# Optimization experiments

Measured on AMD Instinct MI355X. Metric: run time of the kernel, lower is better.

Reference implementation:

```python
"""Hybrid decoder trunk: 4 layers of a macaron hybrid block.

Input  x: (BATCH, SEQ, D_MODEL) float32 residual stream.
Output  : (BATCH, SEQ, D_MODEL) final-RMSNorm-ed residual stream.

Every layer l:
  x += 1/2 * SwiGLU_a(RMSNorm(x))                      (macaron half-step FFN)
  x += Mixer_l(RMSNorm(x))
  x += 1/2 * SwiGLU_b(RMSNorm(x))                      (macaron half-step FFN)
Even l: Mixer = one combined input projection -> [A: sliding-window GQA with
        learned sinks + ALiBi | B: HGRN2 chunkwise gated linear recurrence]
        -> concat head groups -> one output projection.
Odd  l: Mixer = S5 complex-diagonal state space (64 groups of 16 channels,
        64 complex states per group, ZOH, associative scan) + D skip -> GELU -> GLU.
"""
import math
import jax, jax.numpy as jnp
from jax import lax
import numpy as np

D_MODEL = 1024
BATCH = 4
SEQ = 8192
DEPTH = 4

D_FF = 2816
EPS = 1e-6
A_HEADS = 8
A_KV_HEADS = 2
A_HEAD_DIM = 64
WINDOW = 128
B_HEADS = 4
B_KEY_DIM = 128
B_VAL_DIM = 128
B_CHUNK = 32
S5_GROUP = 16
S5_GROUPS = D_MODEL // S5_GROUP
S5_STATE = 64
S5_DT_MIN = 1e-3
S5_DT_MAX = 1e-1

A_Q_W = A_HEADS * A_HEAD_DIM
A_KV_W = A_KV_HEADS * A_HEAD_DIM
B_W = B_HEADS * B_KEY_DIM
MIX_SPLITS = (A_Q_W, A_Q_W + A_KV_W, A_Q_W + 2 * A_KV_W, A_Q_W + 2 * A_KV_W + B_W, A_Q_W + 2 * A_KV_W + 2 * B_W, A_Q_W + 2 * A_KV_W + 3 * B_W)
MIX_IN = A_Q_W + 2 * A_KV_W + 4 * B_W
MIX_OUT = A_Q_W + B_HEADS * B_VAL_DIM
N_EVEN = (DEPTH + 1) // 2
N_ODD = DEPTH // 2


def _rmsnorm(x, g):
    x32 = x.astype(jnp.float32)
    y = x32 * lax.rsqrt(jnp.mean(x32 * x32, axis=-1, keepdims=True) + EPS)
    return (y * g.astype(jnp.float32)).astype(x.dtype)


def _swiglu(h, w_in, w_out):
    gate, up = jnp.split(h @ w_in, 2, axis=-1)
    return (jax.nn.silu(gate) * up) @ w_out


def _alibi_slopes():
    s = 2.0 ** (-8.0 * np.arange(1, A_HEADS + 1) / A_HEADS)
    return jnp.asarray(s, dtype=jnp.float32).reshape(A_KV_HEADS, A_HEADS // A_KV_HEADS)


def _sliding_window_gqa(q, k, v, sinks):
    b, l, _ = q.shape
    nb = l // WINDOW
    grp = A_HEADS // A_KV_HEADS
    qb = q.reshape(b, nb, WINDOW, A_KV_HEADS, grp, A_HEAD_DIM)
    kb = k.reshape(b, nb, WINDOW, A_KV_HEADS, A_HEAD_DIM)
    vb = v.reshape(b, nb, WINDOW, A_KV_HEADS, A_HEAD_DIM)
    pad = ((0, 0), (1, 0), (0, 0), (0, 0), (0, 0))
    kw = jnp.concatenate([jnp.pad(kb[:, :-1], pad), kb], axis=2)
    vw = jnp.concatenate([jnp.pad(vb[:, :-1], pad), vb], axis=2)
    s = jnp.einsum('bnqhgd,bnkhd->bnhgqk', qb, kw, preferred_element_type=jnp.float32) * (A_HEAD_DIM ** -0.5)
    qpos = jnp.arange(WINDOW) + WINDOW
    kpos = jnp.arange(2 * WINDOW)
    dist_i = qpos[:, None] - kpos[None, :]
    in_band = (dist_i >= 0) & (dist_i < WINDOW)
    has_prev = (jnp.arange(nb)[:, None, None] > 0) | (kpos[None, None, :] >= WINDOW)
    mask = in_band[None] & has_prev
    dist = dist_i.astype(jnp.float32)
    s = s - _alibi_slopes()[:, :, None, None] * dist
    s = jnp.where(mask[None, :, None, None], s, -jnp.inf)
    sink = sinks.astype(jnp.float32).reshape(A_KV_HEADS, grp)[None, None, :, :, None, None]
    m = jnp.maximum(jnp.max(s, axis=-1, keepdims=True), sink)
    p = jnp.exp(s - m)
    denom = jnp.sum(p, axis=-1, keepdims=True) + jnp.exp(sink - m)
    o = jnp.einsum('bnhgqk,bnkhd->bnhgqd', p / denom, vw.astype(jnp.float32))
    o = o.transpose(0, 1, 4, 2, 3, 5).reshape(b, l, A_Q_W)
    return o.astype(q.dtype)


def _hgrn2(q, f_logit, i_val, g, lb):
    b, l, _ = q.shape
    nc = l // B_CHUNK

    def heads(t):
        return t.astype(jnp.float32).reshape(b, nc, B_CHUNK, B_HEADS, -1).transpose(0, 3, 1, 2, 4)

    lbh = lb.astype(jnp.float32).reshape(B_HEADS, 1, 1, B_KEY_DIM)
    f = lbh + (1.0 - lbh) * jax.nn.sigmoid(heads(f_logit))
    k = 1.0 - f
    qh = jax.nn.silu(heads(q))
    vh = heads(i_val)
    cum = jnp.cumsum(jnp.log(f), axis=3)
    q_dec = qh * jnp.exp(cum)
    k_inv = k * jnp.exp(-cum)
    k_end = k * jnp.exp(cum[:, :, :, -1:] - cum)
    causal = jnp.tril(jnp.ones((B_CHUNK, B_CHUNK), dtype=bool))
    scores = jnp.where(causal, jnp.einsum('bhnqd,bhnkd->bhnqk', q_dec, k_inv), 0.0)
    o = jnp.einsum('bhnqk,bhnkv->bhnqv', scores, vh)
    chunk_decay = jnp.exp(cum[:, :, :, -1])
    chunk_kv = jnp.einsum('bhnkd,bhnkv->bhndv', k_end, vh)

    def step(state, inp):
        dec, kv = inp
        return dec[..., None] * state + kv, state

    s0 = jnp.zeros((b, B_HEADS, B_KEY_DIM, B_VAL_DIM), jnp.float32)
    _, s_start = lax.scan(step, s0, (jnp.moveaxis(chunk_decay, 2, 0), jnp.moveaxis(chunk_kv, 2, 0)))
    o = o + jnp.einsum('bhnqd,nbhdv->bhnqv', q_dec, s_start)
    o = o.transpose(0, 2, 3, 1, 4).reshape(b, l, B_HEADS, B_VAL_DIM)
    o = o * lax.rsqrt(jnp.mean(o * o, axis=-1, keepdims=True) + EPS)
    gate = jax.nn.silu(g.astype(jnp.float32)).reshape(b, l, B_HEADS, B_VAL_DIM)
    return (o * gate).reshape(b, l, B_HEADS * B_VAL_DIM).astype(q.dtype)


def _complex_linear_combine(e1, e2):
    ar1, ai1, br1, bi1 = e1
    ar2, ai2, br2, bi2 = e2
    ar = ar2 * ar1 - ai2 * ai1
    ai = ar2 * ai1 + ai2 * ar1
    br = ar2 * br1 - ai2 * bi1 + br2
    bi = ar2 * bi1 + ai2 * br1 + bi2
    return (ar, ai, br, bi)


def _s5(u, a_re, a_im, log_step, b_re, b_im, c_re, c_im, d_skip):
    b, l, _ = u.shape
    u32 = u.astype(jnp.float32)
    lam_r = a_re.astype(jnp.float32)
    lam_i = a_im.astype(jnp.float32)
    step = jnp.exp(log_step.astype(jnp.float32))[:, None]
    mag = jnp.exp(step * lam_r)
    ab_r = mag * jnp.cos(step * lam_i)
    ab_i = mag * jnp.sin(step * lam_i)
    den = lam_r * lam_r + lam_i * lam_i
    coef_r = ((ab_r - 1.0) * lam_r + ab_i * lam_i) / den
    coef_i = (ab_i * lam_r - (ab_r - 1.0) * lam_i) / den
    br = b_re.astype(jnp.float32)
    bi = b_im.astype(jnp.float32)
    bb_r = coef_r[..., None] * br - coef_i[..., None] * bi
    bb_i = coef_r[..., None] * bi + coef_i[..., None] * br
    ug = u32.reshape(b, l, S5_GROUPS, S5_GROUP)
    bu_r = jnp.einsum('blgc,gpc->blgp', ug, bb_r)
    bu_i = jnp.einsum('blgc,gpc->blgp', ug, bb_i)
    a_shape = (1, l, S5_GROUPS, S5_STATE)
    ar = jnp.broadcast_to(ab_r[None, None], a_shape)
    ai = jnp.broadcast_to(ab_i[None, None], a_shape)
    _, _, xr, xi = lax.associative_scan(_complex_linear_combine, (ar, ai, bu_r, bu_i), axis=1)
    y = jnp.einsum('blgp,gcp->blgc', xr, c_re.astype(jnp.float32)) - jnp.einsum('blgp,gcp->blgc', xi, c_im.astype(jnp.float32))
    return y.reshape(b, l, D_MODEL) + d_skip.astype(jnp.float32) * u32


def setup_inputs(seed: int = 0) -> dict:
    key = jax.random.key(seed)
    ks = jax.random.split(key, 18)
    f32 = jnp.float32

    def nrm(k, shape, scale):
        return jax.random.normal(k, shape, f32) * scale

    n = jnp.arange(S5_STATE, dtype=f32)
    return {
        'x': nrm(ks[0], (BATCH, SEQ, D_MODEL), 1.0),
        'norm_g': 1.0 + nrm(ks[1], (DEPTH, 3, D_MODEL), 0.02),
        'ffn_w_in': nrm(ks[2], (DEPTH, 2, D_MODEL, 2 * D_FF), D_MODEL ** -0.5),
        'ffn_w_out': nrm(ks[3], (DEPTH, 2, D_FF, D_MODEL), D_FF ** -0.5),
        'mix_w_in': nrm(ks[4], (N_EVEN, D_MODEL, MIX_IN), D_MODEL ** -0.5),
        'attn_sinks': nrm(ks[5], (N_EVEN, A_HEADS), 0.5),
        'hgrn_lb': nrm(ks[6], (N_EVEN, B_HEADS * B_KEY_DIM), 0.1),
        'mix_w_out': nrm(ks[7], (N_EVEN, MIX_OUT, D_MODEL), MIX_OUT ** -0.5),
        's5_a_re': -0.5 + nrm(ks[8], (N_ODD, S5_GROUPS, S5_STATE), 0.01),
        's5_a_im': math.pi * n + nrm(ks[9], (N_ODD, S5_GROUPS, S5_STATE), 0.01),
        's5_log_step': jax.random.uniform(ks[10], (N_ODD, S5_GROUPS), f32, math.log(S5_DT_MIN), math.log(S5_DT_MAX)),
        's5_b_re': nrm(ks[11], (N_ODD, S5_GROUPS, S5_STATE, S5_GROUP), (2 * S5_GROUP) ** -0.5),
        's5_b_im': nrm(ks[12], (N_ODD, S5_GROUPS, S5_STATE, S5_GROUP), (2 * S5_GROUP) ** -0.5),
        's5_c_re': nrm(ks[13], (N_ODD, S5_GROUPS, S5_GROUP, S5_STATE), S5_STATE ** -0.5),
        's5_c_im': nrm(ks[14], (N_ODD, S5_GROUPS, S5_GROUP, S5_STATE), S5_STATE ** -0.5),
        's5_d': nrm(ks[15], (N_ODD, D_MODEL), 1.0),
        's5_w_glu': nrm(ks[16], (N_ODD, D_MODEL, 2 * D_MODEL), D_MODEL ** -0.5),
        'final_g': 1.0 + nrm(ks[17], (D_MODEL,), 0.02),
    }


def reference(x, norm_g, ffn_w_in, ffn_w_out, mix_w_in, attn_sinks, hgrn_lb, mix_w_out, s5_a_re, s5_a_im, s5_log_step, s5_b_re, s5_b_im, s5_c_re, s5_c_im, s5_d, s5_w_glu, final_g):
    lb_p = jax.nn.softmax(hgrn_lb.astype(jnp.float32), axis=0)
    lb_all = jnp.cumsum(lb_p, axis=0) - lb_p[0]
    for layer in range(DEPTH):
        x = x + 0.5 * _swiglu(_rmsnorm(x, norm_g[layer, 0]), ffn_w_in[layer, 0], ffn_w_out[layer, 0])
        h = _rmsnorm(x, norm_g[layer, 1])
        if layer % 2 == 0:
            e = layer // 2
            q_a, k_a, v_a, q_b, f_b, i_b, g_b = jnp.split(h @ mix_w_in[e], MIX_SPLITS, axis=-1)
            attn = _sliding_window_gqa(q_a, k_a, v_a, attn_sinks[e])
            rec = _hgrn2(q_b, f_b, i_b, g_b, lb_all[e])
            mix = jnp.concatenate([attn, rec], axis=-1) @ mix_w_out[e]
        else:
            o = layer // 2
            y = _s5(h, s5_a_re[o], s5_a_im[o], s5_log_step[o], s5_b_re[o], s5_b_im[o], s5_c_re[o], s5_c_im[o], s5_d[o])
            y = jax.nn.gelu(y).astype(x.dtype)
            val, gate = jnp.split(y @ s5_w_glu[o], 2, axis=-1)
            mix = val * jax.nn.sigmoid(gate)
        x = x + mix.astype(x.dtype)
        x = x + 0.5 * _swiglu(_rmsnorm(x, norm_g[layer, 2]), ffn_w_in[layer, 1], ffn_w_out[layer, 1])
    return _rmsnorm(x, final_g)
```

## Files before the change

### kernel.hip

```cpp
#include <hip/hip_runtime.h>
#include <hip/hip_cooperative_groups.h>
#include <cstdio>
#include <cstdint>
namespace cg = cooperative_groups;

#define LAS __attribute__((address_space(3)))
typedef unsigned short bf16_t;
typedef short bf16x8 __attribute__((ext_vector_type(8)));
typedef float f32x4 __attribute__((ext_vector_type(4)));
typedef float f32x2 __attribute__((ext_vector_type(2)));
typedef unsigned u32x4 __attribute__((ext_vector_type(4)));
typedef unsigned u32x2 __attribute__((ext_vector_type(2)));

constexpr int BATCH = 4, SEQ = 8192, DM = 1024, DEPTH = 4, DFF = 2816;
constexpr int M = BATCH * SEQ;
constexpr int MIXIN = 2816;
constexpr float EPS = 1e-6f;
constexpr int NWAVES = 8;

constexpr size_t SZ_WFFN_IN = (size_t)2 * DFF * DM * 2;
constexpr size_t SZ_WFFN_OUT = (size_t)DM * DFF * 2;
constexpr size_t SZ_WMIX_IN = (size_t)MIXIN * DM * 2;
constexpr size_t SZ_WMIX_OUT = (size_t)DM * DM * 2;
constexpr size_t SZ_WGLU = (size_t)2 * DM * DM * 2;
constexpr size_t WS_WFFN_IN = 0;
constexpr size_t WS_WFFN_OUT = WS_WFFN_IN + 8 * SZ_WFFN_IN;
constexpr size_t WS_WMIX_IN = WS_WFFN_OUT + 8 * SZ_WFFN_OUT;
constexpr size_t WS_WMIX_OUT = WS_WMIX_IN + 2 * SZ_WMIX_IN;
constexpr size_t WS_WGLU = WS_WMIX_OUT + 2 * SZ_WMIX_OUT;
constexpr size_t WS_XB = WS_WGLU + 2 * SZ_WGLU;
constexpr size_t WS_ACT = WS_XB + (size_t)M * DM * 2;
constexpr size_t WS_CAT = WS_ACT + (size_t)M * DFF * 2;
constexpr size_t WS_SSQ = WS_CAT + (size_t)M * DM * 2;
constexpr size_t WS_F = WS_SSQ + (size_t)M * 32 * 4;
constexpr size_t WS_QS = WS_F + (size_t)M * 512 * 4;
constexpr size_t WS_OB = WS_QS + (size_t)M * 512 * 4;
constexpr int HNS = 16, HSEG = SEQ / HNS;
constexpr size_t WS_HS = WS_OB + (size_t)M * 512 * 4;
constexpr size_t WS_HD = WS_HS + (size_t)256 * 512 * 32 * 4;
constexpr size_t WS_CTL = WS_HD + (size_t)256 * 512 * 8 * 4;
constexpr size_t CTL_BYTES = 16384;
constexpr size_t WS_END = WS_CTL + CTL_BYTES;

constexpr int RING_BYTES = 131072;
constexpr int TBL_OFF = RING_BYTES;
constexpr int MISC_OFF = RING_BYTES + 12288;
constexpr int LDS_BYTES = 147456;

__device__ __forceinline__ int otid() { int t = threadIdx.x; asm volatile("" : "+v"(t)); return t; }
__device__ __forceinline__ int obid() { int b = blockIdx.x; asm volatile("" : "+s"(b)); return b; }
template <class T> __device__ __forceinline__ T* optr(T* p) { asm volatile("" : "+s"(p)); return p; }
typedef __bf16 bf16x2_t __attribute__((ext_vector_type(2)));
__device__ __forceinline__ unsigned cvt_pk_bf16(float lo, float hi) { const f32x2 v = {lo, hi}; const bf16x2_t b = __builtin_convertvector(v, bf16x2_t); return __builtin_bit_cast(unsigned, b); }
__device__ __forceinline__ float bf2f(unsigned short h) { return __uint_as_float(((unsigned)h) << 16); }
__device__ __forceinline__ float bflo(unsigned w) { return __uint_as_float(w << 16); }
__device__ __forceinline__ float bfhi(unsigned w) { return __uint_as_float(w & 0xffff0000u); }
__device__ __forceinline__ float fast_rcp(float x) { return __builtin_amdgcn_rcpf(x); }
__device__ __forceinline__ float sigmoidf_(float x) { return fast_rcp(1.f + __expf(-x)); }
__device__ __forceinline__ float siluf_(float x) { return x * sigmoidf_(x); }
__device__ __forceinline__ float wave_sum(float v) {
#pragma unroll
    for (int o = 1; o < 64; o <<= 1) v += __shfl_xor(v, o);
    return v;
}
__device__ __forceinline__ void store16_wt(void* p, u32x4 v) { asm volatile("global_store_dwordx4 %0, %1, off sc1" :: "v"(p), "v"(v) : "memory"); }
__device__ __forceinline__ float gelu_tanh(float v) {
    const float u = 0.7978845608028654f * (v + 0.044715f * v * v * v);
    const float t = 1.f - 2.f * fast_rcp(1.f + __expf(2.f * u));
    return 0.5f * v * (1.f + t);
}

struct RsRegs { f32x4 v[4]; };
namespace pg8 {
constexpr int BM = 256, BK = 64, HALF = 128, HTB = HALF * BK * 2, STAGE_BYTES = 8 * HTB, NXCD = 8, WGM = 8;
__device__ __forceinline__ int lds_byte(int r, int c) { const int st = (r >> 4) * 2 + (c >> 5), rr = r & 15, cc = c & 31, ob = rr * 64 + cc * 2; return st * 1024 + (ob ^ (((ob >> 9) & 1) << 5)); }
__device__ __forceinline__ void stage_rc(int b, int& R, int& C) { const int st = b / 1024, sb = b % 1024, swz = sb ^ (((sb >> 9) & 1) << 5); R = (st >> 1) * 16 + swz / 64; C = (st & 1) * 32 + (swz % 64) / 2; }
__device__ __forceinline__ int perm32(int rho) { const int n = rho >> 4, i = rho & 15; return 8 * (i >> 2) + 4 * n + (i & 3); }

struct Unit { int pm, pn; };
struct Gemm { const bf16_t* A; const bf16_t* Bt; int M, N, K; };

struct StaticOrder {
    int nM, nN, nwg, G, c;
    __device__ void init(int M_, int N_, int G_, int c_) { nM = M_ / BM; nN = N_ / BM; nwg = nM * nN; G = G_; c = c_; }
    __device__ bool next(int i, Unit& u) const {
        const long L = (long)i * G + c; if (L >= nwg) return false;
        int wgid = (int)L; { const int q = nwg / NXCD, r = nwg % NXCD, xcd = wgid % NXCD, off = wgid / NXCD; wgid = (xcd < r ? xcd * (q + 1) : r * (q + 1) + (xcd - r) * q) + off; }
        const int nig = WGM * nN, gid = wgid / nig, fm = gid * WGM, gsz = (nM - fm) < WGM ? (nM - fm) : WGM;
        u.pm = fm + ((wgid % nig) % gsz); u.pn = (wgid % nig) / gsz; return true;
    }
};

template <class Epi>
__device__ __forceinline__ void gemm_phase(LAS unsigned char* lds, const Gemm g, const StaticOrder& S, const Epi& E) {
    const int tid = otid(), wid = __builtin_amdgcn_readfirstlane(tid >> 6), lane = tid & 63, wr = wid >> 2, wc = wid & 3, fr = lane & 15, fq = lane >> 4;
    const int K = g.K, nt = K / BK;
    const char* gA = (const char*)optr(g.A); const char* gB = (const char*)optr(g.Bt);
    unsigned voffA[2], voffB[2];
#pragma unroll
    for (int i = 0; i < 2; ++i) { int R, C; stage_rc(tid * 16 + i * 8192, R, C); const int Rb = Epi::PERM ? ((R & ~31) + perm32(R & 31)) : R;
        voffA[i] = (unsigned)(R * K + C) * 2u; voffB[i] = (unsigned)(Rb * K + C) * 2u; }
    const size_t kstep = (size_t)(BK * 2);
    const size_t hstep = (size_t)HALF * K * 2;
    const size_t tstep = 2 * hstep;
    const unsigned ldsw = (unsigned)wid * 1024u;
    const int aoff = lds_byte(wr * 64 + fr, fq * 8), boff = lds_byte(wc * 32 + fr, fq * 8);
#define PG8_SA(b, h) (((b) * 2 + (h)) * HTB)
#define PG8_SB(b, h) ((4 + (b) * 2 + (h)) * HTB)
#define PG8_STAGE(bufoff, gbase, voff) do { _Pragma("unroll") for (int _i = 0; _i < 2; ++_i) \
        __builtin_amdgcn_global_load_lds((const unsigned*)((const char*)(gbase) + (voff)[_i]), (LAS unsigned*)(lds + (bufoff) + ldsw + _i * 8192), 16, 0, 0); } while (0)
#define PG8_LDA(dst, b, h) do { _Pragma("unroll") for (int m = 0; m < 4; ++m) _Pragma("unroll") for (int k = 0; k < 2; ++k) dst[m][k] = *(const LAS bf16x8*)(lds + PG8_SA(b, h) + aoff + m * 2048 + k * 1024); } while (0)
#define PG8_LDB(dst, b, h) do { _Pragma("unroll") for (int n = 0; n < 2; ++n) _Pragma("unroll") for (int k = 0; k < 2; ++k) dst[n][k] = *(const LAS bf16x8*)(lds + PG8_SB(b, h) + boff + n * 2048 + k * 1024); } while (0)
#define PG8_MMA(ai, bj, At, Bt) do { __builtin_amdgcn_s_setprio(1); _Pragma("unroll") for (int m = 0; m < 4; ++m) _Pragma("unroll") for (int n = 0; n < 2; ++n) _Pragma("unroll") for (int k = 0; k < 2; ++k) \
        acc[ai][bj][m][n] = __builtin_amdgcn_mfma_f32_16x16x32_bf16(Bt[n][k], At[m][k], acc[ai][bj][m][n], 0, 0, 0); __builtin_amdgcn_s_setprio(0); } while (0)
#define PG8_WAIT_V(n) asm volatile("s_waitcnt vmcnt(" #n ")" ::: "memory")
#define PG8_WAIT_L(n) asm volatile("s_waitcnt lgkmcnt(" #n ")" ::: "memory")
#define PG8_BAR __builtin_amdgcn_s_barrier()
#define PG8_SCHED __builtin_amdgcn_sched_barrier(0)
    Unit cur, nxt; int ui = 0;
    if (!S.next(0, cur)) return;
    f32x4 acc[2][2][4][2];
#pragma unroll
    for (int a = 0; a < 2; ++a)
#pragma unroll
        for (int b = 0; b < 2; ++b)
#pragma unroll
            for (int m = 0; m < 4; ++m)
#pragma unroll
                for (int n = 0; n < 2; ++n) acc[a][b][m][n] = (f32x4){0.f, 0.f, 0.f, 0.f};
    bf16x8 At[4][2], B0[2][2], B1[2][2];
    const char* cA = gA + (size_t)cur.pm * tstep; const char* cB = gB + (size_t)cur.pn * tstep;
    RsRegs rsr; E.issue(cur, rsr); E.commit(0, rsr);
    int tsel = 0;
    PG8_STAGE(PG8_SB(0, 0), cB, voffB); PG8_STAGE(PG8_SB(0, 1), cB + hstep, voffB); PG8_STAGE(PG8_SA(0, 0), cA, voffA); PG8_STAGE(PG8_SA(0, 1), cA + hstep, voffA);
    if (wr == 1) PG8_BAR;
    PG8_WAIT_V(2); PG8_BAR;
    PG8_STAGE(PG8_SB(1, 0), cB + kstep, voffB); PG8_STAGE(PG8_SA(1, 0), cA + kstep, voffA); PG8_STAGE(PG8_SB(1, 1), cB + hstep + kstep, voffB);
    PG8_WAIT_V(6); PG8_BAR;
    for (;;) {
        const bool has_next = S.next(ui + 1, nxt);
        const char* nA = has_next ? gA + (size_t)nxt.pm * tstep : cA; const char* nB = has_next ? gB + (size_t)nxt.pn * tstep : cB;
        for (int t = 0; t < nt; t += 2) {
            const bool last = (t == nt - 2);
            const char* a1 = cA + (size_t)(t + 1) * kstep;
            const char* a2 = last ? nA : cA + (size_t)(t + 2) * kstep; const char* b2 = last ? nB : cB + (size_t)(t + 2) * kstep;
            const char* a3 = a2 + kstep; const char* b3 = b2 + kstep;
            const int strict = __builtin_amdgcn_readfirstlane(((t == 0) && (ui > 0)) ? 0 : 1);
#define PG8_WAIT_V8R asm volatile("s_waitcnt vmcnt(16)\n\ts_cmp_eq_u32 %0, 0\n\ts_cbranch_scc1 1f\n\ts_waitcnt vmcnt(8)\n1:" :: "s"(strict) : "scc", "memory")
            PG8_LDB(B0, 0, 0); PG8_LDB(B1, 0, 1); PG8_SCHED; PG8_LDA(At, 0, 0); PG8_STAGE(PG8_SA(1, 1), a1 + hstep, voffA);
            PG8_WAIT_V8R;
            PG8_WAIT_L(0); PG8_BAR; PG8_MMA(0, 0, At, B0); PG8_MMA(0, 1, At, B1); PG8_BAR; PG8_SCHED;
            PG8_LDA(At, 0, 1); PG8_STAGE(PG8_SB(0, 0), b2, voffB); PG8_STAGE(PG8_SB(0, 1), b2 + hstep, voffB); PG8_STAGE(PG8_SA(0, 0), a2, voffA);
            PG8_WAIT_V8R;
            PG8_WAIT_L(0); PG8_BAR; PG8_MMA(1, 0, At, B0); PG8_MMA(1, 1, At, B1); PG8_BAR; PG8_SCHED;
            PG8_LDB(B0, 1, 0); PG8_LDB(B1, 1, 1); PG8_SCHED; PG8_LDA(At, 1, 0); PG8_STAGE(PG8_SA(0, 1), a2 + hstep, voffA);
            PG8_WAIT_V(8); PG8_WAIT_L(0); PG8_BAR; PG8_MMA(0, 0, At, B0); PG8_MMA(0, 1, At, B1); PG8_BAR; PG8_SCHED;
            PG8_LDA(At, 1, 1); PG8_STAGE(PG8_SB(1, 0), b3, voffB); PG8_STAGE(PG8_SB(1, 1), b3 + hstep, voffB); PG8_STAGE(PG8_SA(1, 0), a3, voffA);
            PG8_WAIT_V(8); PG8_WAIT_L(0); PG8_BAR; PG8_MMA(1, 0, At, B0); PG8_MMA(1, 1, At, B1); PG8_BAR; PG8_SCHED;
        }
        if (wr == 0) PG8_BAR;
        const bool newpm = has_next && (nxt.pm != cur.pm);
        if (newpm) E.issue(nxt, rsr);
        E(acc, cur, tsel, wr, wc, fr, fq);
        if (!has_next) break;
#pragma unroll
        for (int a = 0; a < 2; ++a)
#pragma unroll
            for (int b = 0; b < 2; ++b)
#pragma unroll
                for (int m = 0; m < 4; ++m)
#pragma unroll
                    for (int n = 0; n < 2; ++n) acc[a][b][m][n] = (f32x4){0.f, 0.f, 0.f, 0.f};
        cur = nxt; cA = nA; cB = nB; ++ui;
        if (newpm) { tsel ^= 1; E.commit(tsel, rsr); }
        if (wr == 1) PG8_BAR;
    }
    PG8_WAIT_V(0);
    PG8_BAR;
#undef PG8_SA
#undef PG8_SB
#undef PG8_STAGE
#undef PG8_LDA
#undef PG8_LDB
#undef PG8_MMA
#undef PG8_WAIT_V
#undef PG8_WAIT_V8R
#undef PG8_WAIT_L
#undef PG8_BAR
#undef PG8_SCHED
}
}
using pg8::Unit;

struct RsTable {
    const float* ssq; int np; LAS float* tbl;
    __device__ __forceinline__ void issue(const Unit& u, RsRegs& R) const {
        const int t = otid(), row = t >> 1, half = t & 1, hn = np >> 1;
        const float* p = ssq + (size_t)(u.pm * 256 + row) * 32 + half * hn;
        R.v[0] = *(const f32x4*)p; R.v[1] = *(const f32x4*)(p + 4);
        if (hn > 8) { R.v[2] = *(const f32x4*)(p + 8); R.v[3] = *(const f32x4*)(p + 12); } else { R.v[2] = (f32x4){0.f, 0.f, 0.f, 0.f}; R.v[3] = R.v[2]; }
    }
    __device__ __forceinline__ void commit(int ui, const RsRegs& R) const {
        const int t = otid(), row = t >> 1, half = t & 1;
        const f32x4 a = (R.v[0] + R.v[1]) + (R.v[2] + R.v[3]);
        float s = (a.x + a.y) + (a.z + a.w);
        s += __shfl_xor(s, 1);
        if (!half) tbl[(ui & 1) * 256 + row] = rsqrtf(s * (1.f / DM) + EPS);
    }
};

struct EpiSwiglu {
    static constexpr bool PERM = true;
    bf16_t* O; RsTable rt;
    __device__ __forceinline__ void issue(const Unit& u, RsRegs& R) const { rt.issue(u, R); }
    __device__ __forceinline__ void commit(int ui, const RsRegs& R) const { rt.commit(ui, R); }
    __device__ __forceinline__ void operator()(const f32x4 (&acc)[2][2][4][2], const Unit& u, int ui, int wr, int wc, int fr, int fq) const {
        const LAS float* tb = rt.tbl + (ui & 1) * 256;
        const int col0 = u.pn * 128 + wc * 32 + 8 * fq;
#pragma unroll
        for (int ai = 0; ai < 2; ++ai)
#pragma unroll
            for (int m = 0; m < 4; ++m) {
                const int r = ai * 128 + wr * 64 + m * 16 + fr; const float rs = tb[r];
                const float nrl = -1.4426950408889634f * rs, rs2 = rs * rs;
                float o[8];
#pragma unroll
                for (int n = 0; n < 2; ++n)
#pragma unroll
                    for (int j = 0; j < 4; ++j) { const float ag = acc[ai][0][m][n][j], au = acc[ai][1][m][n][j];
                        const float e = __builtin_amdgcn_exp2f(ag * nrl);
                        o[n * 4 + j] = (ag * au) * (fast_rcp(1.f + e) * rs2); }
                u32x4 w; w.x = cvt_pk_bf16(o[0], o[1]); w.y = cvt_pk_bf16(o[2], o[3]); w.z = cvt_pk_bf16(o[4], o[5]); w.w = cvt_pk_bf16(o[6], o[7]);
                store16_wt(O + (size_t)(u.pm * 256 + r) * DFF + col0, w);
            }
    }
};

struct EpiMixIn {
    static constexpr bool PERM = true;
    bf16_t* P; float* F; float* QS; const float* lbraw; int e; RsTable rt;
    __device__ __forceinline__ void issue(const Unit& u, RsRegs& R) const { rt.issue(u, R); }
    __device__ __forceinline__ void commit(int ui, const RsRegs& R) const { rt.commit(ui, R); }
    __device__ __forceinline__ void operator()(const f32x4 (&acc)[2][2][4][2], const Unit& u, int ui, int wr, int wc, int fr, int fq) const {
        const LAS float* tb = rt.tbl + (ui & 1) * 256;
        const int mode = (u.pn == 5 || u.pn == 6) ? 1 : ((u.pn == 3 || u.pn == 4) ? 2 : 0);
#pragma unroll
        for (int bj = 0; bj < 2; ++bj) {
            const int col0 = u.pn * 256 + bj * 128 + wc * 32 + 8 * fq;
            float lb[8];
#pragma unroll
            for (int j = 0; j < 8; ++j) lb[j] = 0.f;
            if (mode == 1 && e == 1) {
#pragma unroll
                for (int j = 0; j < 8; ++j) { const int c = col0 - 1280 + j; lb[j] = fast_rcp(1.f + __expf(lbraw[c] - lbraw[512 + c])); }
            }
#pragma unroll
            for (int ai = 0; ai < 2; ++ai)
#pragma unroll
                for (int m = 0; m < 4; ++m) {
                    const int r = ai * 128 + wr * 64 + m * 16 + fr; const float rs = tb[r]; const size_t row = (size_t)(u.pm * 256 + r);
                    float v[8];
#pragma unroll
                    for (int n = 0; n < 2; ++n)
#pragma unroll
                        for (int j = 0; j < 4; ++j) v[n * 4 + j] = acc[ai][bj][m][n][j] * rs;
                    if (mode == 0) {
                        u32x4 w; w.x = cvt_pk_bf16(v[0], v[1]); w.y = cvt_pk_bf16(v[2], v[3]); w.z = cvt_pk_bf16(v[4], v[5]); w.w = cvt_pk_bf16(v[6], v[7]);
                        *(u32x4*)(P + row * MIXIN + col0) = w;
                    } else if (mode == 1) {
#pragma unroll
                        for (int j = 0; j < 8; ++j) v[j] = lb[j] + (1.f - lb[j]) * sigmoidf_(v[j]);
                        float* d = F + row * 512 + (col0 - 1280);
                        *(f32x4*)d = (f32x4){v[0], v[1], v[2], v[3]}; *(f32x4*)(d + 4) = (f32x4){v[4], v[5], v[6], v[7]};
                    } else {
#pragma unroll
                        for (int j = 0; j < 8; ++j) v[j] = siluf_(v[j]);
                        float* d = QS + row * 512 + (col0 - 768);
                        *(f32x4*)d = (f32x4){v[0], v[1], v[2], v[3]}; *(f32x4*)(d + 4) = (f32x4){v[4], v[5], v[6], v[7]};
                    }
                }
        }
    }
};

struct EpiResid {
    static constexpr bool PERM = true;
    const float* base32; bf16_t* xb; float* ssq; float alpha;
    __device__ __forceinline__ void issue(const Unit&, RsRegs&) const {}
    __device__ __forceinline__ void commit(int, const RsRegs&) const {}
    __device__ __forceinline__ void operator()(const f32x4 (&acc)[2][2][4][2], const Unit& u, int ui, int wr, int wc, int fr, int fq) const {
        const int col0 = u.pn * 256 + wc * 32 + 8 * fq;
#pragma unroll
        for (int ai = 0; ai < 2; ++ai)
#pragma unroll
            for (int m = 0; m < 4; ++m) {
                const size_t row = (size_t)(u.pm * 256 + ai * 128 + wr * 64 + m * 16 + fr); const size_t off = row * DM + col0;
                f32x4 bs[2][2];
                if (base32) {
#pragma unroll
                    for (int bj = 0; bj < 2; ++bj)
#pragma unroll
                        for (int n = 0; n < 2; ++n) bs[bj][n] = *(const f32x4*)(base32 + off + bj * 128 + n * 4);
                } else {
#pragma unroll
                    for (int bj = 0; bj < 2; ++bj) { const u32x4 w = *(const u32x4*)(xb + off + bj * 128);
                        bs[bj][0] = (f32x4){bflo(w.x), bfhi(w.x), bflo(w.y), bfhi(w.y)}; bs[bj][1] = (f32x4){bflo(w.z), bfhi(w.z), bflo(w.w), bfhi(w.w)}; }
                }
                float s = 0.f;
#pragma unroll
                for (int bj = 0; bj < 2; ++bj) {
                    const f32x4 o0 = bs[bj][0] + acc[ai][bj][m][0] * alpha, o1 = bs[bj][1] + acc[ai][bj][m][1] * alpha;
                    u32x4 w; w.x = cvt_pk_bf16(o0[0], o0[1]); w.y = cvt_pk_bf16(o0[2], o0[3]); w.z = cvt_pk_bf16(o1[0], o1[1]); w.w = cvt_pk_bf16(o1[2], o1[3]);
                    *(u32x4*)(xb + off + bj * 128) = w;
                    s += ((o0[0] * o0[0] + o0[1] * o0[1]) + (o0[2] * o0[2] + o0[3] * o0[3])) + ((o1[0] * o1[0] + o1[1] * o1[1]) + (o1[2] * o1[2] + o1[3] * o1[3]));
                }
                s += __shfl_xor(s, 16); s += __shfl_xor(s, 32);
                if (fq == 0) ssq[row * 32 + u.pn * 4 + wc] = s;
                asm volatile("" ::: "memory");
            }
    }
};

struct EpiGlu {
    static constexpr bool PERM = true;
    bf16_t* xb; float* ssq;
    __device__ __forceinline__ void issue(const Unit&, RsRegs&) const {}
    __device__ __forceinline__ void commit(int, const RsRegs&) const {}
    __device__ __forceinline__ void operator()(const f32x4 (&acc)[2][2][4][2], const Unit& u, int ui, int wr, int wc, int fr, int fq) const {
        const int col0 = u.pn * 128 + wc * 32 + 8 * fq;
#pragma unroll
        for (int ai = 0; ai < 2; ++ai)
#pragma unroll
            for (int m = 0; m < 4; ++m) {
                const size_t row = (size_t)(u.pm * 256 + ai * 128 + wr * 64 + m * 16 + fr); const size_t off = row * DM + col0;
                const u32x4 bw = *(const u32x4*)(xb + off);
                const float b[8] = {bflo(bw.x), bfhi(bw.x), bflo(bw.y), bfhi(bw.y), bflo(bw.z), bfhi(bw.z), bflo(bw.w), bfhi(bw.w)};
                float o[8]; float s = 0.f;
#pragma unroll
                for (int n = 0; n < 2; ++n)
#pragma unroll
                    for (int j = 0; j < 4; ++j) { o[n * 4 + j] = b[n * 4 + j] + acc[ai][0][m][n][j] * sigmoidf_(acc[ai][1][m][n][j]); s += o[n * 4 + j] * o[n * 4 + j]; }
                u32x4 w; w.x = cvt_pk_bf16(o[0], o[1]); w.y = cvt_pk_bf16(o[2], o[3]); w.z = cvt_pk_bf16(o[4], o[5]); w.w = cvt_pk_bf16(o[6], o[7]);
                *(u32x4*)(xb + off) = w;
                s += __shfl_xor(s, 16); s += __shfl_xor(s, 32);
                if (fq == 0) ssq[row * 32 + u.pn * 4 + wc] = s;
                asm volatile("" ::: "memory");
            }
    }
};

struct Params {
    const float *x, *norm_g, *ffn_w_in, *ffn_w_out, *mix_w_in, *attn_sinks, *hgrn_lb, *mix_w_out;
    const float *s5_a_re, *s5_a_im, *s5_log_step, *s5_b_re, *s5_b_im, *s5_c_re, *s5_c_im, *s5_d, *s5_w_glu, *final_g;
    float* out; unsigned char* ws;
};

struct TItem { const float* W; bf16_t* WT; const float* gs; int K, N, ileave, item; };
__device__ __forceinline__ void titem_load(const TItem& t, int lane, f32x4 (&w)[8], float (&gsc)[8]) {
    const int nblk = t.N / 32, kb = t.item / nblk, nb = t.item % nblk, k0 = 64 * kb, n0 = 32 * nb;
#pragma unroll
    for (int i = 0; i < 8; ++i) { const int kk = 8 * i + (lane >> 3); w[i] = *(const f32x4*)(t.W + (size_t)(k0 + kk) * t.N + n0 + 4 * (lane & 7)); gsc[i] = t.gs ? t.gs[k0 + kk] : 1.f; }
}
__device__ __forceinline__ void titem_process(const TItem& t, int lane, LAS float* scr, const f32x4 (&w)[8], const float (&gsc)[8]) {
    const int nblk = t.N / 32, kb = t.item / nblk, nb = t.item % nblk, k0 = 64 * kb, n0 = 32 * nb, K = t.K;
#pragma unroll
    for (int i = 0; i < 8; ++i) { const int kk = 8 * i + (lane >> 3); LAS float* d = scr + kk * 33 + 4 * (lane & 7); const f32x4 v = w[i] * gsc[i]; d[0] = v.x; d[1] = v.y; d[2] = v.z; d[3] = v.w; if ((i & 1) == 1) asm volatile("s_waitcnt lgkmcnt(0)" ::: "memory"); }
    asm volatile("s_waitcnt lgkmcnt(0)" ::: "memory");
    int d0 = n0;
    if (t.ileave) { const int half = t.N >> 1; d0 = (n0 < half) ? ((n0 >> 7) * 256 + (n0 & 127)) : (((n0 - half) >> 7) * 256 + 128 + ((n0 - half) & 127)); }
    const int c = lane & 7;
#pragma unroll
    for (int j = 0; j < 4; ++j) { const int n = (lane >> 3) + 8 * j; const LAS float* s = scr + (8 * c) * 33 + n;
        u32x4 o; o.x = cvt_pk_bf16(s[0 * 33], s[1 * 33]); o.y = cvt_pk_bf16(s[2 * 33], s[3 * 33]); o.z = cvt_pk_bf16(s[4 * 33], s[5 * 33]); o.w = cvt_pk_bf16(s[6 * 33], s[7 * 33]);
        *(u32x4*)(t.WT + (size_t)(d0 + n) * K + k0 + 8 * c) = o; }
    asm volatile("s_waitcnt lgkmcnt(0)" ::: "memory");
}
constexpr int I_FI = (DM / 64) * (2 * DFF / 32), I_FO = (DFF / 64) * (DM / 32), I_MI = (DM / 64) * (MIXIN / 32), I_MO = (DM / 64) * (DM / 32), I_GL = (DM / 64) * (2 * DM / 32);
constexpr int NITEMS = 8 * I_FI + 8 * I_FO + 2 * I_MI + 2 * I_MO + 2 * I_GL;
__device__ __forceinline__ TItem decode_item(const Params& p, int r) {
    unsigned char* ws = p.ws; TItem t;
    if (r < 8 * I_FI) { const int mi = r / I_FI, l = mi >> 1, j = mi & 1;
        t.W = p.ffn_w_in + (size_t)mi * DM * 2 * DFF; t.K = DM; t.N = 2 * DFF; t.WT = (bf16_t*)(ws + WS_WFFN_IN + mi * SZ_WFFN_IN); t.gs = p.norm_g + (size_t)(l * 3 + (j ? 2 : 0)) * DM; t.ileave = 1; t.item = r - mi * I_FI; return t; }
    r -= 8 * I_FI;
    if (r < 8 * I_FO) { const int mi = r / I_FO;
        t.W = p.ffn_w_out + (size_t)mi * DFF * DM; t.K = DFF; t.N = DM; t.WT = (bf16_t*)(ws + WS_WFFN_OUT + mi * SZ_WFFN_OUT); t.gs = nullptr; t.ileave = 0; t.item = r - mi * I_FO; return t; }
    r -= 8 * I_FO;
// ... 218 lines not shown
                for (int jj = 0; jj < 4; ++jj) { const float pv = __expf(sc[kbi][jj] - mx); sc[kbi][jj] = pv; l += pv; }
            l += __shfl_xor(l, 16); l += __shfl_xor(l, 32); l += __expf(sink - mx);
            f32x4 O[4];
#pragma unroll
            for (int db = 0; db < 4; ++db) O[db] = (f32x4){0.f, 0.f, 0.f, 0.f};
#pragma unroll
            for (int pi = 0; pi < 5; ++pi) {
                const int kb0 = (rb + 2 * pi) < 15 ? (rb + 2 * pi) : 15, kb1 = (rb + 2 * pi + 1) < 15 ? (rb + 2 * pi + 1) : 15;
                const bf16x8 Pb = pack8(sc[2 * pi], sc[2 * pi + 1]);
#pragma unroll
                for (int db = 0; db < 4; ++db) {
                    const bf16x8 Va = ld2x8(VTs + (db * 16 + fr) * AVS + kb0 * 16 + fq * 4, VTs + (db * 16 + fr) * AVS + kb1 * 16 + fq * 4);
                    O[db] = __builtin_amdgcn_mfma_f32_16x16x32_bf16(Va, Pb, O[db], 0, 0, 0);
                }
                asm volatile("s_waitcnt lgkmcnt(0)" ::: "memory");
            }
            const float inv = fast_rcp(l);
            bf16_t* op = cat + (tokblk + irow) * DM + hq * 64 + fq * 4;
#pragma unroll
            for (int db = 0; db < 4; ++db) { u32x2 w; w.x = cvt_pk_bf16(O[db][0] * inv, O[db][1] * inv); w.y = cvt_pk_bf16(O[db][2] * inv, O[db][3] * inv); *(u32x2*)(op + db * 16) = w; }
        }
        asm volatile("s_waitcnt lgkmcnt(0)" ::: "memory"); __builtin_amdgcn_s_barrier(); asm volatile("" ::: "memory");
    }
}

constexpr int S5_SEG = SEQ / NWAVES;
__device__ __forceinline__ void s5_phase(const Params& p, int layer, int oi, LAS unsigned char* lds, int G) {
    const int tid = otid(), lane = tid & 63, wave = __builtin_amdgcn_readfirstlane(tid >> 6);
    LAS unsigned char* wl = lds + wave * 16384;
    LAS bf16_t* U_bf = (LAS bf16_t*)wl;
    LAS float* U_f = (LAS float*)(wl + 1024);
    LAS float* BU = (LAS float*)(wl + 2048);
    LAS bf16_t* XH = (LAS bf16_t*)(wl + 2048 + 8448);
    LAS float* XCH = (LAS float*)(lds + TBL_OFF + 2048);
    const bf16_t* X = (const bf16_t*)(p.ws + WS_XB); const float* ssq = (const float*)(p.ws + WS_SSQ); bf16_t* yb = (bf16_t*)(p.ws + WS_CAT);
    const int fr = lane & 15, fq = lane >> 4;
    const int bid_ = obid(), vb_ = (G % 8 == 0) ? (bid_ % 8) * (G / 8) + bid_ / 8 : bid_;
    for (int item = vb_; item < BATCH * 64; item += G) {
        const int b = item >> 6, g = item & 63;
        const size_t gp = ((size_t)oi * 64 + g) * 64 + lane;
        const float lr = p.s5_a_re[gp], li = p.s5_a_im[gp];
        const float step = __expf(p.s5_log_step[oi * 64 + g]);
        const float mag = expf(step * lr);
        float sn, cs; sincosf(step * li, &sn, &cs);
        const float abr = mag * cs, abi = mag * sn;
        const float den = lr * lr + li * li;
        const float cfr = ((abr - 1.f) * lr + abi * li) / den, cfi = (abi * lr - (abr - 1.f) * li) / den;
        {
            LAS bf16_t* BBm = (LAS bf16_t*)BU;
            const f32x4* brp = (const f32x4*)(p.s5_b_re + gp * 16); const f32x4* bip = (const f32x4*)(p.s5_b_im + gp * 16);
            unsigned wr_[8], wi_[8];
#pragma unroll
            for (int c4 = 0; c4 < 4; ++c4) { const f32x4 br = brp[c4], bi = bip[c4];
                float r_[4], i_[4];
#pragma unroll
                for (int j = 0; j < 4; ++j) { r_[j] = cfr * br[j] - cfi * bi[j]; i_[j] = cfr * bi[j] + cfi * br[j]; }
                wr_[c4 * 2] = cvt_pk_bf16(r_[0], r_[1]); wr_[c4 * 2 + 1] = cvt_pk_bf16(r_[2], r_[3]); wi_[c4 * 2] = cvt_pk_bf16(i_[0], i_[1]); wi_[c4 * 2 + 1] = cvt_pk_bf16(i_[2], i_[3]); }
            LAS u32x4* rr = (LAS u32x4*)(BBm + lane * 32); LAS u32x4* ri = (LAS u32x4*)(BBm + (64 + lane) * 32);
            rr[0] = (u32x4){wr_[0], wr_[1], wr_[2], wr_[3]}; rr[1] = (u32x4){wr_[4], wr_[5], wr_[6], wr_[7]}; rr[2] = (u32x4){0u, 0u, 0u, 0u}; rr[3] = (u32x4){0u, 0u, 0u, 0u}; asm volatile("s_waitcnt lgkmcnt(0)" ::: "memory");
            ri[0] = (u32x4){wi_[0], wi_[1], wi_[2], wi_[3]}; ri[1] = (u32x4){wi_[4], wi_[5], wi_[6], wi_[7]}; ri[2] = (u32x4){0u, 0u, 0u, 0u}; ri[3] = (u32x4){0u, 0u, 0u, 0u};
            asm volatile("" ::: "memory");
        }
        bf16x8 Bop[8], Cop[4];
#pragma unroll
        for (int nb = 0; nb < 8; ++nb) Bop[nb] = *(const LAS bf16x8*)((LAS bf16_t*)BU + (nb * 16 + fr) * 32 + fq * 8);
#pragma unroll
        for (int ks = 0; ks < 4; ++ks) {
            const float* src = ((ks < 2) ? p.s5_c_re : p.s5_c_im) + (((size_t)oi * 64 + g) * 16 + fr) * 64 + (ks & 1) * 32 + fq * 8;
            const f32x4 a = *(const f32x4*)src, c = *(const f32x4*)(src + 4); const float sg = (ks < 2) ? 1.f : -1.f;
            u32x4 w; w.x = cvt_pk_bf16(sg * a[0], sg * a[1]); w.y = cvt_pk_bf16(sg * a[2], sg * a[3]); w.z = cvt_pk_bf16(sg * c[0], sg * c[1]); w.w = cvt_pk_bf16(sg * c[2], sg * c[3]);
            Cop[ks] = __builtin_bit_cast(bf16x8, w);
        }
        const float dsk = p.s5_d[oi * DM + g * 16 + fr];
        const int ut = lane >> 2, ucq = lane & 3;
        const f32x4 gn4 = *(const f32x4*)(p.norm_g + (size_t)(layer * 3 + 1) * DM + g * 16 + ucq * 4);
        asm volatile("s_waitcnt lgkmcnt(0)" ::: "memory");
        { LAS u32x4* z = (LAS u32x4*)U_bf; z[lane] = (u32x4){0u, 0u, 0u, 0u}; } asm volatile("" ::: "memory");
        const size_t tokbase = (size_t)b * SEQ + (size_t)wave * S5_SEG;
        float xr = 0.f, xi = 0.f;
        bf16_t yprev[4] = {0, 0, 0, 0};
#pragma unroll 1
        for (int pass = 0; pass < 2; ++pass) {
            u32x2 xn = *(const u32x2*)(X + (tokbase + ut) * DM + g * 16 + ucq * 4);
            f32x4 sq = *(const f32x4*)(ssq + (tokbase + ut) * 32 + ucq * 4);
#pragma unroll 1
            for (int t0 = 0; t0 < S5_SEG; t0 += 16) {
                const f32x4 xc = (f32x4){bflo(xn.x), bfhi(xn.x), bflo(xn.y), bfhi(xn.y)}, sc = sq;
                { const int tn = (t0 + 16 < S5_SEG) ? (t0 + 16) : t0;
                  xn = *(const u32x2*)(X + (tokbase + tn + ut) * DM + g * 16 + ucq * 4); sq = *(const f32x4*)(ssq + (tokbase + tn + ut) * 32 + ucq * 4); }
                if (pass && t0 > 0) {
#pragma unroll
                    for (int j = 0; j < 4; ++j) yb[(tokbase + t0 - 16 + fq * 4 + j) * DM + g * 16 + fr] = yprev[j];
                }
                float s = (sc.x + sc.y) + (sc.z + sc.w);
                s += __int_as_float(__builtin_amdgcn_mov_dpp(__float_as_int(s), 0xB1, 0xF, 0xF, true));
                s += __int_as_float(__builtin_amdgcn_mov_dpp(__float_as_int(s), 0x4E, 0xF, 0xF, true));
                const float rs = rsqrtf(s * (1.f / DM) + EPS);
                const f32x4 u4 = xc * rs * gn4;
                *(LAS f32x4*)(U_f + ut * 16 + ucq * 4) = u4;
                { u32x2 w; w.x = cvt_pk_bf16(u4[0], u4[1]); w.y = cvt_pk_bf16(u4[2], u4[3]); *(LAS u32x2*)(U_bf + ut * 32 + ucq * 4) = w; } asm volatile("" ::: "memory");
                const bf16x8 ua = *(const LAS bf16x8*)(U_bf + fr * 32 + fq * 8);
#pragma unroll
                for (int nb = 0; nb < 8; ++nb) {
                    f32x4 r = __builtin_amdgcn_mfma_f32_16x16x32_bf16(ua, Bop[nb], (f32x4){0.f, 0.f, 0.f, 0.f}, 0, 0, 0);
#pragma unroll
                    for (int j = 0; j < 4; ++j) BU[(fq * 4 + j) * 132 + nb * 16 + fr] = r[j];
                } asm volatile("" ::: "memory");
                float br_[16], bi_[16];
#pragma unroll
                for (int tt = 0; tt < 16; ++tt) { br_[tt] = BU[tt * 132 + lane]; bi_[tt] = BU[tt * 132 + 64 + lane]; if ((tt & 7) == 7) asm volatile("s_waitcnt lgkmcnt(0)" ::: "memory"); }
#pragma unroll
                for (int tt = 0; tt < 16; ++tt) {
                    const float bur = br_[tt], bui = bi_[tt];
                    const float nxr = abr * xr - abi * xi + bur, nxi = abr * xi + abi * xr + bui;
                    xr = nxr; xi = nxi;
                    if (pass) { XH[tt * 136 + lane] = (bf16_t)(cvt_pk_bf16(xr, 0.f) & 0xffffu); XH[tt * 136 + 64 + lane] = (bf16_t)(cvt_pk_bf16(xi, 0.f) & 0xffffu); }
                } asm volatile("" ::: "memory");
                if (pass) {
                    f32x4 y = (f32x4){0.f, 0.f, 0.f, 0.f};
#pragma unroll
                    for (int ks = 0; ks < 4; ++ks) { const bf16x8 xa = *(const LAS bf16x8*)(XH + fr * 136 + ks * 32 + fq * 8); y = __builtin_amdgcn_mfma_f32_16x16x32_bf16(xa, Cop[ks], y, 0, 0, 0); }
#pragma unroll
                    for (int j = 0; j < 4; ++j) { const int t = fq * 4 + j; const float v = gelu_tanh(y[j] + dsk * U_f[t * 16 + fr]);
                        yprev[j] = (bf16_t)(cvt_pk_bf16(v, 0.f) & 0xffffu); }
                } asm volatile("" ::: "memory");
            }
            if (pass) {
#pragma unroll
                for (int j = 0; j < 4; ++j) yb[(tokbase + S5_SEG - 16 + fq * 4 + j) * DM + g * 16 + fr] = yprev[j];
            }
            if (pass == 0) {
                XCH[(wave * 64 + lane) * 2] = xr; XCH[(wave * 64 + lane) * 2 + 1] = xi;
                float pr = abr, pi = abi;
#pragma unroll
                for (int q = 0; q < 10; ++q) { const float nr = pr * pr - pi * pi, ni = 2.f * pr * pi; pr = nr; pi = ni; }
                __syncthreads();
                float sr = 0.f, si = 0.f;
                for (int v = 0; v < wave; ++v) { const float er = XCH[(v * 64 + lane) * 2], ei = XCH[(v * 64 + lane) * 2 + 1];
                    const float nr = pr * sr - pi * si + er, ni = pr * si + pi * sr + ei; sr = nr; si = ni; }
                xr = sr; xi = si;
            }
        }
        __syncthreads();
    }
}

__device__ __forceinline__ void final_norm(const Params& p, int G) {
    const int tid = otid(), lane = tid & 63, wave = tid >> 6;
    const int gw = obid() * NWAVES + wave, NGW = G * NWAVES;
    const bf16_t* xb = (const bf16_t*)(p.ws + WS_XB);
    f32x4 gv[4];
#pragma unroll
    for (int j = 0; j < 4; ++j) gv[j] = ((const f32x4*)p.final_g)[lane + 64 * j];
    for (int m = gw; m < M; m += NGW) {
        const u32x2* xr = (const u32x2*)(xb + (size_t)m * DM) + lane;
        f32x4* orow = (f32x4*)(p.out + (size_t)m * DM) + lane;
        f32x4 v[4]; float s = 0.f;
#pragma unroll
        for (int j = 0; j < 4; ++j) { const u32x2 w = xr[64 * j]; v[j] = (f32x4){bflo(w.x), bfhi(w.x), bflo(w.y), bfhi(w.y)}; s += (v[j].x * v[j].x + v[j].y * v[j].y) + (v[j].z * v[j].z + v[j].w * v[j].w); }
        const float rs = rsqrtf(wave_sum(s) * (1.f / DM) + EPS);
#pragma unroll
        for (int j = 0; j < 4; ++j) orow[64 * j] = v[j] * rs * gv[j];
    }
}

#define XB_TMO      128
#define XB_XCNT(j)  (256  + 64 * (j))
#define XB_XSUB(j)  (1280 + 64 * (j))
#define XB_XGEN(j)  (2304 + 64 * (j))
#define XB_TOP      3328
#define XB_TOPGEN   3392
#define XCD_BAR_WORDS 3456
#define XB_SPIN_CAP (1u << 18)
__device__ __forceinline__ unsigned xb_ld(unsigned* p)              { return __hip_atomic_load(p, __ATOMIC_RELAXED, __HIP_MEMORY_SCOPE_AGENT); }
__device__ __forceinline__ unsigned xb_add(unsigned* p, unsigned v) { return __hip_atomic_fetch_add(p, v, __ATOMIC_RELAXED, __HIP_MEMORY_SCOPE_AGENT); }
__device__ __forceinline__ unsigned xb_xcc_id() { return (unsigned)__builtin_amdgcn_s_getreg((3 << 11) | 20) & 0xFu; }
#define XB_SPIN(cond, bar) do { unsigned _sp = 0; while (cond) { __builtin_amdgcn_s_sleep(1); \
    if ((++_sp & 255u) == 0u) { if (xb_ld(&(bar)[XB_TMO])) break; if (_sp > XB_SPIN_CAP) { atomicAdd(&(bar)[XB_TMO], 1u); break; } } } } while (0)
struct XcdBarrier { unsigned* bar; unsigned x; volatile LAS unsigned* st; };
__device__ __forceinline__ XcdBarrier xcd_barrier_post(unsigned* bar, volatile LAS unsigned* st) {
    XcdBarrier b; b.bar = bar; b.x = xb_xcc_id(); b.st = st;
    if (threadIdx.x == 0) (void)xb_add(&bar[XB_XCNT(b.x)], 1u);
    return b;
}
__device__ __forceinline__ void xcd_barrier_complete(unsigned* bar, unsigned x, unsigned& nloc, unsigned& nx) {
    const unsigned G = gridDim.x * gridDim.y * gridDim.z;
    unsigned sum, cnt, mine, sp = 0u;
    for (;;) {
        sum = 0u; cnt = 0u; mine = 0u;
#pragma unroll
        for (unsigned j = 0; j < 16; ++j) { const unsigned c = xb_ld(&bar[XB_XCNT(j)]); sum += c; cnt += (c > 0u) ? 1u : 0u; mine = (j == x) ? c : mine; }
        if (sum == G) break;
        __builtin_amdgcn_s_sleep(1);
        if ((++sp & 255u) == 0u) { if (xb_ld(&bar[XB_TMO])) break; if (sp > XB_SPIN_CAP) { atomicAdd(&bar[XB_TMO], 1u); break; } }
    }
    nloc = mine > 0u ? mine : 1u; nx = cnt > 0u ? cnt : 1u;
}
__device__ __forceinline__ void xcd_barrier(const XcdBarrier& b) {
    asm volatile("s_waitcnt vmcnt(0)" ::: "memory");
    __syncthreads();
    if (threadIdx.x == 0) {
        unsigned* bar = b.bar;
        __builtin_amdgcn_s_waitcnt(0);
        unsigned nloc = b.st[0], nx = b.st[1];
        if (nloc == 0u) { xcd_barrier_complete(bar, b.x, nloc, nx); b.st[0] = nloc; b.st[1] = nx; }
        const unsigned old = xb_add(&bar[XB_XSUB(b.x)], 1u);
        const unsigned gen = old / nloc;
        if (old + 1u == (gen + 1u) * nloc) {
            __builtin_amdgcn_fence(__ATOMIC_RELEASE, "agent");
            asm volatile("s_waitcnt vmcnt(0)" ::: "memory");
            const unsigned og = xb_add(&bar[XB_TOP], 1u);
            const unsigned tg = og / nx;
            if (og + 1u == (tg + 1u) * nx) xb_add(&bar[XB_TOPGEN], 1u);
            else XB_SPIN(xb_ld(&bar[XB_TOPGEN]) == tg, bar);
            __builtin_amdgcn_fence(__ATOMIC_ACQUIRE, "agent");
            xb_add(&bar[XB_XGEN(b.x)], 1u);
            asm volatile("s_waitcnt vmcnt(0)" ::: "memory");
        } else {
            XB_SPIN(xb_ld(&bar[XB_XGEN(b.x)]) == gen, bar);
            __builtin_amdgcn_fence(__ATOMIC_ACQUIRE, "agent");
            asm volatile("s_waitcnt vmcnt(0)" ::: "memory");
        }
    }
    __syncthreads();
}

__global__ void __launch_bounds__(NWAVES * 64, 2) hybrid_fwd(Params p) {
    extern __shared__ __attribute__((aligned(16))) unsigned char lds_raw[];
    LAS unsigned char* lds = (LAS unsigned char*)lds_raw;
    cg::grid_group grid = cg::this_grid();
    const int G = gridDim.x;
    unsigned char* ws = p.ws;
    bf16_t* xb = (bf16_t*)(ws + WS_XB); bf16_t* act = (bf16_t*)(ws + WS_ACT); bf16_t* cat = (bf16_t*)(ws + WS_CAT);
    float* ssq = (float*)(ws + WS_SSQ);
    LAS float* tbl = (LAS float*)(lds + TBL_OFF);

    volatile LAS unsigned* misc = (volatile LAS unsigned*)(lds + MISC_OFF);
    if (threadIdx.x < 2) misc[threadIdx.x] = 0u;
    __syncthreads();
    const XcdBarrier xbar = xcd_barrier_post((unsigned*)(ws + WS_CTL), misc);
    prologue_phase(p, lds, G);
    grid.sync();

    int np = 16;
    const float* base = p.x;
#pragma unroll 1
    for (int layer = 0; layer < DEPTH; ++layer) {
#pragma unroll 1
        for (int j = 0; j < 2; ++j) {
            const int mi = layer * 2 + j;
            {
                pg8::Gemm g{xb, (const bf16_t*)(ws + WS_WFFN_IN + mi * SZ_WFFN_IN), M, 2 * DFF, DM};
                pg8::StaticOrder S; S.init(M, 2 * DFF, G, obid());
                EpiSwiglu E{act, RsTable{ssq, np, tbl}};
                pg8::gemm_phase<EpiSwiglu>(lds, g, S, E);
            }
            xcd_barrier(xbar);
            {
                pg8::Gemm g{act, (const bf16_t*)(ws + WS_WFFN_OUT + mi * SZ_WFFN_OUT), M, DM, DFF};
                pg8::StaticOrder S; S.init(M, DM, G, obid());
                EpiResid E{base, xb, ssq, 0.5f};
                pg8::gemm_phase<EpiResid>(lds, g, S, E);
            }
            base = nullptr; np = 16;
            xcd_barrier(xbar);
            if (j == 0) {
                if ((layer & 1) == 0) {
                    const int e = layer >> 1;
                    {
                        pg8::Gemm g{xb, (const bf16_t*)(ws + WS_WMIX_IN + e * SZ_WMIX_IN), M, MIXIN, DM};
                        pg8::StaticOrder S; S.init(M, MIXIN, G, obid());
                        EpiMixIn E{act, (float*)(ws + WS_F), (float*)(ws + WS_QS), p.hgrn_lb, e, RsTable{ssq, np, tbl}};
                        pg8::gemm_phase<EpiMixIn>(lds, g, S, E);
                    }
                    xcd_barrier(xbar);
                    for (int it = obid(); it < 256; it += G) hgrn_mma<false>(p, it, lds);
                    attn_mma(p, e, lds, G);
                    xcd_barrier(xbar);
                    for (int it = obid(); it < 256; it += G) hgrn_mma<true>(p, it, lds);
                    xcd_barrier(xbar);
                    {
                        pg8::Gemm g{cat, (const bf16_t*)(ws + WS_WMIX_OUT + e * SZ_WMIX_OUT), M, DM, DM};
                        pg8::StaticOrder S; S.init(M, DM, G, obid());
                        EpiResid E{base, xb, ssq, 1.0f};
                        pg8::gemm_phase<EpiResid>(lds, g, S, E);
                    }
                    np = 16;
                    xcd_barrier(xbar);
                } else {
                    const int oi = layer >> 1;
                    s5_phase(p, layer, oi, lds, G);
                    xcd_barrier(xbar);
                    {
                        pg8::Gemm g{cat, (const bf16_t*)(ws + WS_WGLU + oi * SZ_WGLU), M, 2 * DM, DM};
                        pg8::StaticOrder S; S.init(M, 2 * DM, G, obid());
                        EpiGlu E{xb, ssq};
                        pg8::gemm_phase<EpiGlu>(lds, g, S, E);
                    }
                    np = 32;
                    xcd_barrier(xbar);
                }
            }
        }
    }
    final_norm(p, G);
}

extern "C" void kernel_launch(void* const* d_in, const int* in_sizes, int n_in, void* d_out, int out_size, void* d_ws, size_t ws_size, hipStream_t stream) {
    static int grid = 0;
    if (grid == 0) {
        if (n_in != 18 || in_sizes[0] != M * DM || out_size != M * DM || ws_size < WS_END) {
            fprintf(stderr, "kernel_launch: unexpected shapes: n_in %d in0 %d out %d ws %zu (need %zu)\n", n_in, n_in > 0 ? in_sizes[0] : -1, out_size, ws_size, (size_t)WS_END); grid = -1; return; }
        int dev = 0, cus = 0, per_cu = 0;
        hipGetDevice(&dev);
        hipDeviceGetAttribute(&cus, hipDeviceAttributeMultiprocessorCount, dev);
// ... 16 lines not shown
```

Before: 6.005 ms.

## Use DPP wave reduction, plain stores in SwiGLU epilogue, two-row final norm

Three unrelated tweaks. The wave sum now uses DPP row moves plus readlanes instead of a six-step shuffle butterfly. The SwiGLU intermediate store drops its sc1 write-through inline asm for an ordinary vector store. The final RMSNorm loop handles two rows per wave per iteration to overlap loads. Risks: the DPP reduction must still give the full 64-lane sum, and the plain store may change cache or coherence behaviour for the consumer.

```diff
diff --git a/kernel.hip b/kernel.hip
--- a/kernel.hip
+++ b/kernel.hip
@@ -59,11 +59,14 @@
 __device__ __forceinline__ float sigmoidf_(float x) { return fast_rcp(1.f + __expf(-x)); }
 __device__ __forceinline__ float siluf_(float x) { return x * sigmoidf_(x); }
 __device__ __forceinline__ float wave_sum(float v) {
-#pragma unroll
-    for (int o = 1; o < 64; o <<= 1) v += __shfl_xor(v, o);
-    return v;
-}
-__device__ __forceinline__ void store16_wt(void* p, u32x4 v) { asm volatile("global_store_dwordx4 %0, %1, off sc1" :: "v"(p), "v"(v) : "memory"); }
+    v += __int_as_float(__builtin_amdgcn_mov_dpp(__float_as_int(v), 0xB1, 0xF, 0xF, true));
+    v += __int_as_float(__builtin_amdgcn_mov_dpp(__float_as_int(v), 0x4E, 0xF, 0xF, true));
+    v += __int_as_float(__builtin_amdgcn_mov_dpp(__float_as_int(v), 0x124, 0xF, 0xF, true));
+    v += __int_as_float(__builtin_amdgcn_mov_dpp(__float_as_int(v), 0x128, 0xF, 0xF, true));
+    const float r0 = __int_as_float(__builtin_amdgcn_readlane(__float_as_int(v), 0)), r1 = __int_as_float(__builtin_amdgcn_readlane(__float_as_int(v), 16));
+    const float r2 = __int_as_float(__builtin_amdgcn_readlane(__float_as_int(v), 32)), r3 = __int_as_float(__builtin_amdgcn_readlane(__float_as_int(v), 48));
+    return (r0 + r1) + (r2 + r3);
+}
 __device__ __forceinline__ float gelu_tanh(float v) {
     const float u = 0.7978845608028654f * (v + 0.044715f * v * v * v);
     const float t = 1.f - 2.f * fast_rcp(1.f + __expf(2.f * u));
@@ -231,7 +234,7 @@
                         const float e = __builtin_amdgcn_exp2f(ag * nrl);
                         o[n * 4 + j] = (ag * au) * (fast_rcp(1.f + e) * rs2); }
                 u32x4 w; w.x = cvt_pk_bf16(o[0], o[1]); w.y = cvt_pk_bf16(o[2], o[3]); w.z = cvt_pk_bf16(o[4], o[5]); w.w = cvt_pk_bf16(o[6], o[7]);
-                store16_wt(O + (size_t)(u.pm * 256 + r) * DFF + col0, w);
+                *(u32x4*)(O + (size_t)(u.pm * 256 + r) * DFF + col0) = w;
             }
     }
 };
@@ -756,15 +759,21 @@
     f32x4 gv[4];
 #pragma unroll
     for (int j = 0; j < 4; ++j) gv[j] = ((const f32x4*)p.final_g)[lane + 64 * j];
-    for (int m = gw; m < M; m += NGW) {
-        const u32x2* xr = (const u32x2*)(xb + (size_t)m * DM) + lane;
-        f32x4* orow = (f32x4*)(p.out + (size_t)m * DM) + lane;
-        f32x4 v[4]; float s = 0.f;
-#pragma unroll
-        for (int j = 0; j < 4; ++j) { const u32x2 w = xr[64 * j]; v[j] = (f32x4){bflo(w.x), bfhi(w.x), bflo(w.y), bfhi(w.y)}; s += (v[j].x * v[j].x + v[j].y * v[j].y) + (v[j].z * v[j].z + v[j].w * v[j].w); }
-        const float rs = rsqrtf(wave_sum(s) * (1.f / DM) + EPS);
-#pragma unroll
-        for (int j = 0; j < 4; ++j) orow[64 * j] = v[j] * rs * gv[j];
+    for (int m = gw; m < M; m += 2 * NGW) {
+        const int m2 = (m + NGW < M) ? (m + NGW) : m;
+        const u32x2* xr0 = (const u32x2*)(xb + (size_t)m * DM) + lane; const u32x2* xr1 = (const u32x2*)(xb + (size_t)m2 * DM) + lane;
+        u32x2 w0[4], w1[4];
+#pragma unroll
+        for (int j = 0; j < 4; ++j) { w0[j] = xr0[64 * j]; w1[j] = xr1[64 * j]; }
+        f32x4 v0[4], v1[4]; float s0 = 0.f, s1 = 0.f;
+#pragma unroll
+        for (int j = 0; j < 4; ++j) {
+            v0[j] = (f32x4){bflo(w0[j].x), bfhi(w0[j].x), bflo(w0[j].y), bfhi(w0[j].y)}; v1[j] = (f32x4){bflo(w1[j].x), bfhi(w1[j].x), bflo(w1[j].y), bfhi(w1[j].y)};
+            s0 += (v0[j].x * v0[j].x + v0[j].y * v0[j].y) + (v0[j].z * v0[j].z + v0[j].w * v0[j].w); s1 += (v1[j].x * v1[j].x + v1[j].y * v1[j].y) + (v1[j].z * v1[j].z + v1[j].w * v1[j].w); }
+        const float rs0 = rsqrtf(wave_sum(s0) * (1.f / DM) + EPS), rs1 = rsqrtf(wave_sum(s1) * (1.f / DM) + EPS);
+        f32x4* o0 = (f32x4*)(p.out + (size_t)m * DM) + lane; f32x4* o1 = (f32x4*)(p.out + (size_t)m2 * DM) + lane;
+#pragma unroll
+        for (int j = 0; j < 4; ++j) { o0[64 * j] = v0[j] * rs0 * gv[j]; o1[64 * j] = v1[j] * rs1 * gv[j]; }
     }
 }
 
```

New measurement: 5.941 ms. Within noise of the previous version (-1.1%).
